# Kernel tuning notes

Measured on AMD Instinct MI355X. Metric: run time of the kernel, lower is better.

Reference implementation:

```python
"""One inference step of a 2-layer hybrid decoder trunk with Hymba-style parallel head groups.

Each layer: sandwich RMSNorm around (i) a token-mixing sub-layer whose single combined input
projection feeds four parallel mixers (multi-scale causal pooling | Conformer convolution module |
chunked causal spatial-gating MLP | short gated convolution), concatenated into one output
projection, and (ii) a dense squared-ReLU MLP. Prompt and sample requests share all weights.

Inputs:
  x_prompt    (BATCH, SEQ, D_MODEL)          positions 0..SEQ-1 (new sequences)
  x_sample    (DEC_BATCH, DEC_SEQ, D_MODEL)  positions PAST_LEN..PAST_LEN+DEC_SEQ-1
  state_pool  (DEPTH, DEC_BATCH, POOL_BUF, GROUP_WIDTH)       last 15 pooling-mixer input rows
  state_conv  (DEPTH, DEC_BATCH, CONV_WIDTH-1, GROUP_WIDTH)   last 30 GLU outputs (depthwise conv input)
  state_short (DEPTH, DEC_BATCH, SHORT_WIDTH-1, GROUP_WIDTH)  last 2 gated rows C*h (short conv input)
  weights with a leading DEPTH axis.
Returns the tuple
  (y_prompt (BATCH, SEQ, D_MODEL),
   y_sample (DEC_BATCH, DEC_SEQ, D_MODEL),
   new_pool_prompt  (DEPTH, BATCH, 15, 256),      new_pool_sample  (DEPTH, DEC_BATCH, 15, 256),
   new_conv_prompt  (DEPTH, BATCH, 30, 256),      new_conv_sample  (DEPTH, DEC_BATCH, 30, 256),
   new_short_prompt (DEPTH, BATCH, 2, 256),       new_short_sample (DEPTH, DEC_BATCH, 2, 256),
   chunk_v_sample   (DEPTH, DEC_BATCH, DEC_SEQ, 256))  normalised v rows opening the new 128-chunk
"""
import jax, jax.numpy as jnp
from jax import lax

D_MODEL = 1024
BATCH = 8
SEQ = 2048
DEPTH = 2
DEC_BATCH = 128
DEC_SEQ = 4
PAST_LEN = 16384

MIX_WIDTH = D_MODEL
N_MIXERS = 4
GROUP_WIDTH = MIX_WIDTH // N_MIXERS
N_SUB = 4
SUB_DIM = GROUP_WIDTH // N_SUB
POOL_WINDOWS = (2, 4, 8, 16)
POOL_BUF = max(POOL_WINDOWS) - 1
CONV_WIDTH = 31
SHORT_WIDTH = 3
CHUNK = 128
D_FF = 4 * D_MODEL
EPS = 1e-6
IN_WIDTH = GROUP_WIDTH * (1 + 2 + 2 + 3)


def rms_norm(x, g):
    xf = x.astype(jnp.float32)
    y = xf * lax.rsqrt(jnp.mean(xf * xf, axis=-1, keepdims=True) + EPS)
    return (y * g.astype(jnp.float32)).astype(x.dtype)


def layer_norm(x, g, b):
    xf = x.astype(jnp.float32)
    mu = jnp.mean(xf, axis=-1, keepdims=True)
    xc = xf - mu
    var = jnp.mean(xc * xc, axis=-1, keepdims=True)
    y = xc * lax.rsqrt(var + EPS) * g.astype(jnp.float32) + b.astype(jnp.float32)
    return y.astype(x.dtype)


def causal_depthwise_conv(x, buf, w):
    """x (B,T,C), buf (B,K-1,C) previous inputs, w (K,C); y[t] = sum_k w[k] * in[t-K+1+k]."""
    ext = jnp.concatenate([buf.astype(x.dtype), x], axis=1)
    k = w.shape[0]
    y = lax.conv_general_dilated(ext, w.astype(ext.dtype)[:, None, :], window_strides=(1,),
                                 padding="VALID", dimension_numbers=("NWC", "WIO", "NWC"),
                                 feature_group_count=x.shape[-1])
    return y, ext[:, ext.shape[1] - (k - 1):]


def pool_mixer(a, buf, pos0, w_pool, scale):
    """Multi-scale trailing mean pooling minus identity, per-group linear map, per-channel scale.
    a (B,T,256), buf (B,15,256), w_pool (4,64,64), scale (256,)."""
    bn, t, _ = a.shape
    p = POOL_BUF
    ext = jnp.concatenate([buf.astype(jnp.float32), a.astype(jnp.float32)], axis=1)
    cs = jnp.concatenate([jnp.zeros((bn, 1, GROUP_WIDTH), jnp.float32),
                          jnp.cumsum(ext, axis=1)], axis=1)
    pos = pos0 + jnp.arange(t)
    cur = ext[:, p:]
    outs = []
    for gi, w in enumerate(POOL_WINDOWS):
        sl = slice(gi * SUB_DIM, (gi + 1) * SUB_DIM)
        win_sum = cs[:, p + 1:p + 1 + t, sl] - cs[:, p + 1 - w:p + 1 - w + t, sl]
        cnt = jnp.minimum(w, pos + 1).astype(jnp.float32)[None, :, None]
        outs.append(win_sum / cnt - cur[..., sl])
    d = jnp.stack(outs, axis=2)
    y = jnp.einsum("btgc,gcd->btgd", d, w_pool.astype(jnp.float32)).reshape(bn, t, GROUP_WIDTH)
    y = y * scale.astype(jnp.float32)
    return y.astype(a.dtype), ext[:, ext.shape[1] - p:].astype(a.dtype)


def conformer_conv(z, buf, conv_w, conv_b, ln_g, ln_b):
    """GLU -> causal depthwise conv (31) -> per-head LayerNorm -> swish. z (B,T,512)."""
    p, gate = jnp.split(z, 2, axis=-1)
    g = p * jax.nn.sigmoid(gate)
    c, new_buf = causal_depthwise_conv(g, buf, conv_w)
    c = c + conv_b
    bn, t, _ = c.shape
    c = layer_norm(c.reshape(bn, t, N_SUB, SUB_DIM), ln_g.reshape(N_SUB, SUB_DIM),
                   ln_b.reshape(N_SUB, SUB_DIM))
    return jax.nn.silu(c).reshape(bn, t, GROUP_WIDTH), new_buf


def chunk_spatial_gating(z, ln_g, ln_b, w_s, b_s):
    """u * (W_s v + b) within 128-aligned chunks, W_s lower-triangular per head. z (B,T,512).
    The first local row is a chunk start (positions 0 and PAST_LEN are multiples of CHUNK)."""
    bn, t, _ = z.shape
    u, v = jnp.split(z, 2, axis=-1)
    v = layer_norm(v.reshape(bn, t, N_SUB, SUB_DIM), ln_g.reshape(N_SUB, SUB_DIM),
                   ln_b.reshape(N_SUB, SUB_DIM))
    n_chunks = -(-t // CHUNK)
    pad = n_chunks * CHUNK - t
    vp = jnp.pad(v, ((0, 0), (0, pad), (0, 0), (0, 0))).reshape(bn, n_chunks, CHUNK, N_SUB, SUB_DIM)
    mask = jnp.tril(jnp.ones((CHUNK, CHUNK), dtype=bool))
    w_causal = jnp.where(mask[None], w_s, jnp.zeros((), w_s.dtype))
    s = jnp.einsum("hts,bnshd->bnthd", w_causal, vp) + jnp.transpose(b_s)[None, None, :, :, None]
    s = s.reshape(bn, n_chunks * CHUNK, N_SUB, SUB_DIM)[:, :t].reshape(bn, t, GROUP_WIDTH)
    return u * s, v.reshape(bn, t, GROUP_WIDTH)


def short_gated_conv(z, buf, w):
    """B * conv3(C * h), z (B,T,768) = [B | C | h]."""
    bg, cg, h = jnp.split(z, 3, axis=-1)
    c, new_buf = causal_depthwise_conv(cg * h, buf, w)
    return bg * c, new_buf


def decoder_layer(x, pos0, pool_buf, conv_buf, short_buf, g_mix_pre, g_mix_post, g_ffn_pre,
                  g_ffn_post, w_in, w_out, w_pool, pool_scale, conv_w, conv_b, conv_ln_g,
                  conv_ln_b, sgu_ln_g, sgu_ln_b, sgu_w, sgu_b, short_w, w_up, w_down):
    gw = GROUP_WIDTH
    h = rms_norm(x, g_mix_pre)
    z = h @ w_in
    y_a, nb_pool = pool_mixer(z[..., :gw], pool_buf, pos0, w_pool, pool_scale)
    y_b, nb_conv = conformer_conv(z[..., gw:3 * gw], conv_buf, conv_w, conv_b, conv_ln_g, conv_ln_b)
    y_c, v_rows = chunk_spatial_gating(z[..., 3 * gw:5 * gw], sgu_ln_g, sgu_ln_b, sgu_w, sgu_b)
    y_d, nb_short = short_gated_conv(z[..., 5 * gw:], short_buf, short_w)
    o = jnp.concatenate([y_a, y_b, y_c, y_d], axis=-1) @ w_out
    x = x + rms_norm(o, g_mix_post)
    f = rms_norm(x, g_ffn_pre)
    f = jnp.square(jax.nn.relu(f @ w_up)) @ w_down
    x = x + rms_norm(f, g_ffn_post)
    return x, nb_pool, nb_conv, nb_short, v_rows


def setup_inputs(seed: int = 0) -> dict:
    key = jax.random.key(seed)
    ks = jax.random.split(key, 24)

    def nrm(k, shape, scale):
        return jax.random.normal(k, shape, jnp.float32) * scale

    return {
        "x_prompt": nrm(ks[0], (BATCH, SEQ, D_MODEL), 1.0),
        "x_sample": nrm(ks[1], (DEC_BATCH, DEC_SEQ, D_MODEL), 1.0),
        "state_pool": nrm(ks[2], (DEPTH, DEC_BATCH, POOL_BUF, GROUP_WIDTH), 1.0),
        "state_conv": nrm(ks[3], (DEPTH, DEC_BATCH, CONV_WIDTH - 1, GROUP_WIDTH), 0.5),
        "state_short": nrm(ks[4], (DEPTH, DEC_BATCH, SHORT_WIDTH - 1, GROUP_WIDTH), 1.0),
        "norm_mix_pre": 1.0 + nrm(ks[5], (DEPTH, D_MODEL), 0.1),
        "norm_mix_post": 1.0 + nrm(ks[6], (DEPTH, D_MODEL), 0.1),
        "norm_ffn_pre": 1.0 + nrm(ks[7], (DEPTH, D_MODEL), 0.1),
        "norm_ffn_post": 1.0 + nrm(ks[8], (DEPTH, D_MODEL), 0.1),
        "w_in": nrm(ks[9], (DEPTH, D_MODEL, IN_WIDTH), D_MODEL ** -0.5),
        "w_out": nrm(ks[10], (DEPTH, MIX_WIDTH, D_MODEL), MIX_WIDTH ** -0.5),
        "w_pool": nrm(ks[11], (DEPTH, N_SUB, SUB_DIM, SUB_DIM), SUB_DIM ** -0.5),
        "pool_scale": 1.0 + nrm(ks[12], (DEPTH, GROUP_WIDTH), 0.1),
        "conv_w": nrm(ks[13], (DEPTH, CONV_WIDTH, GROUP_WIDTH), CONV_WIDTH ** -0.5),
        "conv_b": nrm(ks[14], (DEPTH, GROUP_WIDTH), 0.01),
        "conv_ln_g": 1.0 + nrm(ks[15], (DEPTH, GROUP_WIDTH), 0.1),
        "conv_ln_b": nrm(ks[16], (DEPTH, GROUP_WIDTH), 0.01),
        "sgu_ln_g": 1.0 + nrm(ks[17], (DEPTH, GROUP_WIDTH), 0.1),
        "sgu_ln_b": nrm(ks[18], (DEPTH, GROUP_WIDTH), 0.01),
        "sgu_w": nrm(ks[19], (DEPTH, N_SUB, CHUNK, CHUNK), CHUNK ** -0.5),
        "sgu_b": 1.0 + nrm(ks[20], (DEPTH, N_SUB, CHUNK), 0.1),
        "short_w": nrm(ks[21], (DEPTH, SHORT_WIDTH, GROUP_WIDTH), SHORT_WIDTH ** -0.5),
        "w_ffn_up": nrm(ks[22], (DEPTH, D_MODEL, D_FF), D_MODEL ** -0.5),
        "w_ffn_down": nrm(ks[23], (DEPTH, D_FF, D_MODEL), D_FF ** -0.5),
    }


def reference(x_prompt, x_sample, state_pool, state_conv, state_short, norm_mix_pre,
              norm_mix_post, norm_ffn_pre, norm_ffn_post, w_in, w_out, w_pool, pool_scale,
              conv_w, conv_b, conv_ln_g, conv_ln_b, sgu_ln_g, sgu_ln_b, sgu_w, sgu_b, short_w,
              w_ffn_up, w_ffn_down):
    bp = x_prompt.shape[0]
    yp = x_prompt
    ys = x_sample
    pool_p, pool_s, conv_p, conv_s, short_p, short_s, v_s = [], [], [], [], [], [], []
    for l in range(DEPTH):
        params = (norm_mix_pre[l], norm_mix_post[l], norm_ffn_pre[l], norm_ffn_post[l], w_in[l],
                  w_out[l], w_pool[l], pool_scale[l], conv_w[l], conv_b[l], conv_ln_g[l],
                  conv_ln_b[l], sgu_ln_g[l], sgu_ln_b[l], sgu_w[l], sgu_b[l], short_w[l],
                  w_ffn_up[l], w_ffn_down[l])
        yp, pa, pb, pd, _ = decoder_layer(
            yp, 0,
            jnp.zeros((bp, POOL_BUF, GROUP_WIDTH), yp.dtype),
            jnp.zeros((bp, CONV_WIDTH - 1, GROUP_WIDTH), yp.dtype),
            jnp.zeros((bp, SHORT_WIDTH - 1, GROUP_WIDTH), yp.dtype),
            *params)
        ys, sa, sb, sd, sv = decoder_layer(ys, PAST_LEN, state_pool[l], state_conv[l],
                                           state_short[l], *params)
        pool_p.append(pa); pool_s.append(sa)
        conv_p.append(pb); conv_s.append(sb)
        short_p.append(pd); short_s.append(sd)
        v_s.append(sv)
    return (yp, ys, jnp.stack(pool_p), jnp.stack(pool_s), jnp.stack(conv_p), jnp.stack(conv_s),
            jnp.stack(short_p), jnp.stack(short_s), jnp.stack(v_s))
```

## Files before the change

### kernel.hip

```cpp
#include <hip/hip_runtime.h>
#include <hip/hip_cooperative_groups.h>
#include <cstdio>
#include <cstdint>
namespace pg8 {
#define PG8_LAS __attribute__((address_space(3)))
typedef unsigned short bf16_t;
typedef short bf16x8 __attribute__((ext_vector_type(8)));
typedef float f32x4 __attribute__((ext_vector_type(4)));
typedef unsigned u32x4 __attribute__((ext_vector_type(4)));
constexpr int BM = 256, BK = 64, HALF = 128, HTB = HALF * BK * 2  , STAGE_BYTES = 8 * HTB, NXCD = 8, WGM = 8;

__host__ __device__ __forceinline__ int lds_byte(int r, int c) { const int st = (r >> 4) * 2 + (c >> 5), rr = r & 15, cc = c & 31, ob = rr * 64 + cc * 2; return st * 1024 + (ob ^ (((ob >> 9) & 1) << 5)); }
__host__ __device__ __forceinline__ void stage_rc(int b, int& R, int& C) { const int st = b / 1024, sb = b % 1024, swz = sb ^ (((sb >> 9) & 1) << 5); R = (st >> 1) * 16 + swz / 64; C = (st & 1) * 32 + (swz % 64) / 2; }
__host__ __device__ __forceinline__ int perm32(int rho) { const int n = rho >> 4, i = rho & 15; return 8 * (i >> 2) + 4 * n + (i & 3); }

struct Unit { int pm, pn; };
struct Gemm { const bf16_t* A; const bf16_t* Bt; int M, N, K; };

struct StaticOrder {
    int nM, nN, nwg, G, c;
    __host__ __device__ void init(int M, int N, int G_, int c_) { nM = M / BM; nN = N / BM; nwg = nM * nN; G = G_; c = c_; }
    __host__ __device__ bool next(int i, Unit& u) const {
        const long L = (long)i * G + c; if (L >= nwg) return false;
        int wgid = (int)L; { const int q = nwg / NXCD, r = nwg % NXCD, xcd = wgid % NXCD, off = wgid / NXCD; wgid = (xcd < r ? xcd * (q + 1) : r * (q + 1) + (xcd - r) * q) + off; }
        const int nig = WGM * nN, gid = wgid / nig, fm = gid * WGM, gsz = (nM - fm) < WGM ? (nM - fm) : WGM;
        u.pm = fm + ((wgid % nig) % gsz); u.pn = (wgid % nig) / gsz; return true;
    }
    __device__ __forceinline__ void a_ready(const Unit&) const {}
    __device__ __forceinline__ void done(const Unit&) const {}
};

__device__ __forceinline__ unsigned cvt_pk_bf16(float lo, float hi) { unsigned r; asm volatile("v_cvt_pk_bf16_f32 %0, %1, %2" : "=v"(r) : "v"(lo), "v"(hi)); return r; }
__device__ __forceinline__ float relu_sq(float x) { float r; asm volatile("v_max_f32 %0, 0, %1" : "=v"(r) : "v"(x)); return r * r; }
template <int ACT  > struct EpiBf16 {
    static constexpr bool PERM = true, AFTER_DRAIN = false;
    bf16_t* O; int ldc;
    __device__ __forceinline__ void operator()(const f32x4 (&acc)[2][2][4][2], const Unit& u, int wr, int wc, int fr, int fq) const {
        const int row0 = u.pm * BM + wr * 64 + fr; const int col0 = u.pn * BM + wc * 32 + 8 * fq;
#pragma unroll
        for (int ai = 0; ai < 2; ++ai)
#pragma unroll
            for (int m = 0; m < 4; ++m) { bf16_t* rowp = O + (size_t)(row0 + ai * HALF + m * 16) * ldc + col0;
#pragma unroll
                for (int bj = 0; bj < 2; ++bj) { f32x4 v0 = acc[ai][bj][m][0], v1 = acc[ai][bj][m][1];
                    if (ACT == 1) {
#pragma unroll
                        for (int e = 0; e < 4; ++e) { v0[e] = relu_sq(v0[e]); v1[e] = relu_sq(v1[e]); } }
                    u32x4 w; w.x = cvt_pk_bf16(v0[0], v0[1]); w.y = cvt_pk_bf16(v0[2], v0[3]); w.z = cvt_pk_bf16(v1[0], v1[1]); w.w = cvt_pk_bf16(v1[2], v1[3]);
// ... 119 lines not shown
#undef PG8_BAR
#undef PG8_SCHED
}
}

namespace cg = cooperative_groups;
#define LAS __attribute__((address_space(3)))
typedef unsigned short bf16;
typedef unsigned v4u __attribute__((ext_vector_type(4)));
typedef unsigned v2u __attribute__((ext_vector_type(2)));
typedef float f32x4 __attribute__((ext_vector_type(4)));
typedef short bf16x8 __attribute__((ext_vector_type(8)));

constexpr int NWAVES = 8;
constexpr int DM = 1024, FF = 4096, INW = 2048, GW = 256;
constexpr int MP = 16384, MS = 512, MT = MP + MS;
constexpr int SEQ = 2048, NBP = 8, NSB = 128, ST = 4, DEPTH = 2;
constexpr float EPS = 1e-6f;
constexpr size_t MiB = 1u << 20;
constexpr size_t WS_SGUW = 1 * MiB;
constexpr size_t WS_W = 2 * MiB, W_LAYER = 22 * MiB, W_IN = 0, W_OUT = 4 * MiB, W_UP = 6 * MiB, W_DN = 14 * MiB;
constexpr size_t WS_XN = 46 * MiB, WS_O = 79 * MiB, WS_H = 112 * MiB, WS_Z = 112 * MiB, WS_CAT = 178 * MiB, WS_X = 244 * MiB  , WS_END = 246 * MiB;
constexpr int CW_SEAM = 4096, SEAM_BANK = 4096;
constexpr int LDS_BYTES = 147456;
constexpr int MISC_OFF = LDS_BYTES - 256;
constexpr size_t WS_CTL = 0, CTL_ZERO_BYTES = 128 * 1024;
constexpr int WAVE_SCR = 17408;
constexpr size_t OUT_Y = 0;
constexpr size_t OUT_POOL_P = (size_t)MT * DM;
constexpr size_t OUT_POOL_S = OUT_POOL_P + (size_t)DEPTH * NBP * 15 * GW;
constexpr size_t OUT_CONV_P = OUT_POOL_S + (size_t)DEPTH * NSB * 15 * GW;
constexpr size_t OUT_CONV_S = OUT_CONV_P + (size_t)DEPTH * NBP * 30 * GW;
constexpr size_t OUT_SHORT_P = OUT_CONV_S + (size_t)DEPTH * NSB * 30 * GW;
constexpr size_t OUT_SHORT_S = OUT_SHORT_P + (size_t)DEPTH * NBP * 2 * GW;
constexpr size_t OUT_V_S = OUT_SHORT_S + (size_t)DEPTH * NSB * 2 * GW;
constexpr size_t OUT_END = OUT_V_S + (size_t)DEPTH * NSB * ST * GW;

__device__ __forceinline__ float bf2f(bf16 b) { return __uint_as_float(((unsigned)b) << 16); }
__device__ __forceinline__ unsigned f2bf(float f) { unsigned u = __float_as_uint(f); return (u + 0x7fffu + ((u >> 16) & 1u)) >> 16; }
__device__ __forceinline__ unsigned pk2(float lo, float hi) { return f2bf(lo) | (f2bf(hi) << 16); }
template <int CTRL, int ROWMASK> __device__ __forceinline__ float dpp_get(float v) { return __int_as_float(__builtin_amdgcn_update_dpp(0, __float_as_int(v), CTRL, ROWMASK, 0xF, false)); }
__device__ __forceinline__ float sum8(float v) { v += dpp_get<0xB1, 0xF>(v); v += dpp_get<0x4E, 0xF>(v); v += dpp_get<0x141, 0xF>(v); return v; }
__device__ __forceinline__ float wave_sum(float v) {
    v = sum8(v); v += dpp_get<0x140, 0xF>(v); v += dpp_get<0x142, 0xA>(v); v += dpp_get<0x143, 0xC>(v);
    return __int_as_float(__builtin_amdgcn_readlane(__float_as_int(v), 63));
}
__device__ __forceinline__ void unpack8(const v4u w, float (&f)[8]) {
    f[0] = __uint_as_float(w.x << 16); f[1] = __uint_as_float(w.x & 0xffff0000u); f[2] = __uint_as_float(w.y << 16); f[3] = __uint_as_float(w.y & 0xffff0000u);
    f[4] = __uint_as_float(w.z << 16); f[5] = __uint_as_float(w.z & 0xffff0000u); f[6] = __uint_as_float(w.w << 16); f[7] = __uint_as_float(w.w & 0xffff0000u); }
__device__ __forceinline__ v4u pack8(const float (&f)[8]) { v4u w; w.x = pg8::cvt_pk_bf16(f[0], f[1]); w.y = pg8::cvt_pk_bf16(f[2], f[3]); w.z = pg8::cvt_pk_bf16(f[4], f[5]); w.w = pg8::cvt_pk_bf16(f[6], f[7]); return w; }
__device__ __forceinline__ v4u ld16(const bf16* p) { return *(const v4u*)p; }
__device__ __forceinline__ float sigm(float x) { return 1.f / (1.f + __expf(-x)); }
#define LDS_WAIT() asm volatile("s_waitcnt lgkmcnt(0)" ::: "memory")

__device__ __forceinline__ void transpose_item(const float* __restrict__ W, int K, int N, bf16* __restrict__ WT, const float* __restrict__ gk, LAS float* scr, int item, int lane) {
    const int nblk = N / 32, kb = item / nblk, nb = item % nblk, k0 = 64 * kb, n0 = 32 * nb;
#pragma unroll 8
    for (int i = 0; i < 32; ++i) { const int kk = 2 * i + (lane >> 5); float v = W[(size_t)(k0 + kk) * N + n0 + (lane & 31)]; if (gk) v *= gk[k0 + kk]; scr[kk * 33 + (lane & 31)] = v; }
    LDS_WAIT();
    const int c = lane & 7;
#pragma unroll
    for (int j = 0; j < 4; ++j) { const int n = (lane >> 3) + 8 * j; const LAS float* s = scr + (8 * c) * 33 + n;
        v4u o; o.x = pk2(s[0 * 33], s[1 * 33]); o.y = pk2(s[2 * 33], s[3 * 33]); o.z = pk2(s[4 * 33], s[5 * 33]); o.w = pk2(s[6 * 33], s[7 * 33]);
        *(v4u*)(WT + (size_t)(n0 + n) * K + k0 + 8 * c) = o; }
    LDS_WAIT();
}
struct TrDesc { const float* W; bf16* WT; const float* gk; int K, N, k0, n0; };
// ... 56 lines not shown
        so += (o[j].x * o[j].x + o[j].y * o[j].y) + (o[j].z * o[j].z + o[j].w * o[j].w); }
    const float rs = rsqrtf(wave_sum(so) * (1.f / DM) + EPS); float s1 = 0.f;
    f32x4* Xr = (f32x4*)Xrow + lane;
#pragma unroll
    for (int j = 0; j < 4; ++j) { f32x4 x = r.x[j] + o[j] * rs * gg[j]; r.x[j] = x; s1 += (x.x * x.x + x.y * x.y) + (x.z * x.z + x.w * x.w); Xr[64 * j] = x; }
    if (write_xn) { const float r1 = rsqrtf(wave_sum(s1) * (1.f / DM) + EPS); v2u* o8 = (v2u*)xnrow + lane;
#pragma unroll
        for (int j = 0; j < 4; ++j) { v2u w; w.x = pg8::cvt_pk_bf16(r.x[j].x * r1, r.x[j].y * r1); w.y = pg8::cvt_pk_bf16(r.x[j].z * r1, r.x[j].w * r1); o8[64 * j] = w; } }
}

template <bool SAMPLE>
__device__ __forceinline__ void pool_unit(const bf16* __restrict__ Z, bf16* __restrict__ CAT, const float* __restrict__ state, float* __restrict__ newp,
                                          int seq, int t0, int nrows, int g, int lane) {
    const int c = g * 64 + lane, w = 2 << g;
    const size_t rowbase = SAMPLE ? (size_t)MP + (size_t)seq * ST : (size_t)seq * SEQ;
    const bf16* zc = Z + rowbase * INW + c;
    const float* st = state + (size_t)seq * 15 * GW + c;
#define POOL_A(e) ((e) >= 0 ? bf2f(zc[(size_t)(e) * INW]) : (SAMPLE ? st[(15 + (e)) * GW] : 0.f))
    float S = 0.f;
    for (int j = 1; j < w; ++j) S += POOL_A(t0 - j);
#pragma unroll 4
    for (int t = t0; t < t0 + nrows; ++t) {
        const float a = POOL_A(t); S += a;
        const float cnt = SAMPLE ? (float)w : (float)(t + 1 < w ? t + 1 : w);
        CAT[(rowbase + t) * DM + c] = (bf16)f2bf(S / cnt - a);
        const int e = t - w + 1; S -= POOL_A(e);
    }
    const int T = SAMPLE ? ST : SEQ;
    if (t0 + nrows == T) {
        for (int j = 0; j < 15; ++j) { const int e = T - 15 + j; newp[((size_t)seq * 15 + j) * GW + c] = POOL_A(e); }
    }
#undef POOL_A
}
template <bool SAMPLE>
__device__ __forceinline__ void short_unit(const bf16* __restrict__ Z, bf16* __restrict__ CAT, const float* __restrict__ state, float* __restrict__ news,
                                           const float* __restrict__ sw, int seq, int t0, int nrows, int h, int lane) {
    const int c = h * 64 + lane;
    const size_t rowbase = SAMPLE ? (size_t)MP + (size_t)seq * ST : (size_t)seq * SEQ;
    const bf16* zc = Z + rowbase * INW + c;
    const float* st = state + (size_t)seq * 2 * GW + c;
    const float w0 = sw[c], w1 = sw[GW + c], w2 = sw[2 * GW + c];
#define SH_E(e) ((e) >= 0 ? bf2f(zc[(size_t)(e) * INW + 1536]) * bf2f(zc[(size_t)(e) * INW + 1792]) : (SAMPLE ? st[(2 + (e)) * GW] : 0.f))
    float e2 = SH_E(t0 - 2), e1 = SH_E(t0 - 1);
#pragma unroll 4
    for (int t = t0; t < t0 + nrows; ++t) {
        const float e0 = SH_E(t); const float bg = bf2f(zc[(size_t)t * INW + 1280]);
        CAT[(rowbase + t) * DM + 768 + c] = (bf16)f2bf(bg * (w0 * e2 + w1 * e1 + w2 * e0));
        e2 = e1; e1 = e0;
    }
    const int T = SAMPLE ? ST : SEQ;
    if (t0 + nrows == T) { news[((size_t)seq * 2 + 0) * GW + c] = e2; news[((size_t)seq * 2 + 1) * GW + c] = e1; }
#undef SH_E
}
template <bool SAMPLE>
__device__ __forceinline__ void conv_unit(const bf16* __restrict__ Z, bf16* __restrict__ CAT, const float* __restrict__ state, float* __restrict__ newc,
                                          const float* __restrict__ cw, const float* __restrict__ cb, const float* __restrict__ lg, const float* __restrict__ lb,
                                          int seq, int t0, int nrows, int h, LAS float* gL, int lane) {
    const int c = h * 64 + lane;
    const size_t rowbase = SAMPLE ? (size_t)MP + (size_t)seq * ST : (size_t)seq * SEQ;
    const bf16* zc = Z + rowbase * INW + c;
    bf16* oc = CAT + rowbase * DM + 256 + c;
    const int T = SAMPLE ? ST : SEQ;
    const bool last = (t0 + nrows == T);
    const int nin = nrows + 30;
#pragma unroll 4
    for (int r = 0; r < nin; ++r) { const int s = t0 - 30 + r; float gs = 0.f;
        if (s >= 0) { const unsigned off = (unsigned)s * INW; const float p = bf2f(zc[off + 256]), gt = bf2f(zc[off + 512]); gs = p * sigm(gt); }
        else if (SAMPLE) gs = state[((size_t)seq * 30 + 30 + s) * GW + c];
        if (last && s >= T - 30) newc[((size_t)seq * 30 + (s - (T - 30))) * GW + c] = gs;
        gL[r * 64 + lane] = gs; }
    LDS_WAIT();
    float wk[31];
#pragma unroll
    for (int k = 0; k < 31; ++k) wk[k] = cw[k * GW + c];
    const float bias = cb[c], gg = lg[c], bb = lb[c];
#pragma unroll 1
    for (int tq = 0; tq < nrows; tq += 4) {
        float acc[4] = {bias, bias, bias, bias};
#pragma unroll
        for (int r = 0; r < 34; ++r) { const float gv = gL[(tq + r) * 64 + lane];
#pragma unroll
            for (int q = 0; q < 4; ++q) { const int k = r - q; if (k >= 0 && k <= 30) acc[q] += wk[k] * gv; } }
#pragma unroll
        for (int q = 0; q < 4; ++q) { const float cv = acc[q];
            const float mean = wave_sum(cv) * (1.f / 64.f); const float d = cv - mean;
            const float var = wave_sum(d * d) * (1.f / 64.f);
            const float y = d * rsqrtf(var + EPS) * gg + bb;
            oc[(unsigned)(t0 + tq + q) * DM] = (bf16)f2bf(y * sigm(y)); }
    }
    LDS_WAIT();
}
template <int W>
__device__ __forceinline__ void pool_unit_p(const bf16* __restrict__ Z, bf16* __restrict__ CAT, float* __restrict__ newp, int seq, int t0, int g, int lane) {
    const int rr = lane >> 3, cg = lane & 7, c0 = g * 64 + cg * 8, tb = t0 + rr * 8;
    const size_t rowbase = (size_t)seq * SEQ;
    const bf16* zb = Z + (rowbase + tb) * INW + c0;
    v4u raw[W + 7];
#pragma unroll
    for (int j = 0; j < W + 7; ++j) { const int dj = j - (W - 1); raw[j] = (tb + dj >= 0) ? ld16(zb + (long)dj * INW) : (v4u){0u, 0u, 0u, 0u}; }
    float S[8];
#pragma unroll
    for (int i = 0; i < 8; ++i) S[i] = 0.f;
#pragma unroll
    for (int j = 0; j < W - 1; ++j) { float f[8]; unpack8(raw[j], f);
#pragma unroll
        for (int i = 0; i < 8; ++i) S[i] += f[i]; }
    bf16* ob = CAT + (rowbase + tb) * DM + c0;
    const bool lastseg = (t0 + 64 == SEQ);
#pragma unroll
    for (int j = 0; j < 8; ++j) { float a[8], o[8], od[8]; unpack8(raw[j + W - 1], a); unpack8(raw[j], od);
        const int t = tb + j; const float inv = 1.f / (float)(t + 1 < W ? t + 1 : W);
#pragma unroll
        for (int i = 0; i < 8; ++i) { S[i] += a[i]; o[i] = S[i] * inv - a[i]; S[i] -= od[i]; }
        *(v4u*)(ob + j * DM) = pack8(o);
        if (lastseg && t >= SEQ - 15) { float* np = newp + ((size_t)seq * 15 + (t - (SEQ - 15))) * GW + c0; *(f32x4*)np = (f32x4){a[0], a[1], a[2], a[3]}; *(f32x4*)(np + 4) = (f32x4){a[4], a[5], a[6], a[7]}; }
    }
}
__device__ __forceinline__ void short_unit_p(const bf16* __restrict__ Z, bf16* __restrict__ CAT, float* __restrict__ news, const float* __restrict__ sw, int seq, int t0, int h, int lane) {
    const int rr = lane >> 3, cg = lane & 7, c0 = h * 64 + cg * 8, tb = t0 + rr * 8;
    const size_t rowbase = (size_t)seq * SEQ;
    const bf16* zb = Z + (rowbase + tb) * INW + c0;
    v4u Bv[8], Cv[10], Hv[10];
#pragma unroll
    for (int j = 0; j < 10; ++j) { const int dj = j - 2; const bool ok = (tb + dj >= 0);
        Cv[j] = ok ? ld16(zb + (long)dj * INW + 1536) : (v4u){0u, 0u, 0u, 0u}; Hv[j] = ok ? ld16(zb + (long)dj * INW + 1792) : (v4u){0u, 0u, 0u, 0u};
        if (j >= 2) Bv[j - 2] = ld16(zb + (long)dj * INW + 1280); }
    float w0[8], w1[8], w2[8];
#pragma unroll
    for (int i = 0; i < 8; ++i) { w0[i] = sw[c0 + i]; w1[i] = sw[GW + c0 + i]; w2[i] = sw[2 * GW + c0 + i]; }
    float e2[8], e1[8];
    { float c[8], hh[8]; unpack8(Cv[0], c); unpack8(Hv[0], hh);
#pragma unroll
      for (int i = 0; i < 8; ++i) e2[i] = c[i] * hh[i];
      unpack8(Cv[1], c); unpack8(Hv[1], hh);
#pragma unroll
      for (int i = 0; i < 8; ++i) e1[i] = c[i] * hh[i]; }
    bf16* ob = CAT + (rowbase + tb) * DM + 768 + c0;
#pragma unroll
    for (int j = 0; j < 8; ++j) { float c[8], hh[8], b[8], o[8]; unpack8(Cv[j + 2], c); unpack8(Hv[j + 2], hh); unpack8(Bv[j], b);
#pragma unroll
        for (int i = 0; i < 8; ++i) { const float e0 = c[i] * hh[i]; o[i] = b[i] * (w0[i] * e2[i] + w1[i] * e1[i] + w2[i] * e0); e2[i] = e1[i]; e1[i] = e0; }
        *(v4u*)(ob + j * DM) = pack8(o); }
    if (t0 + 64 == SEQ && rr == 7) { float* np = news + (size_t)seq * 2 * GW + c0;
        *(f32x4*)np = (f32x4){e2[0], e2[1], e2[2], e2[3]}; *(f32x4*)(np + 4) = (f32x4){e2[4], e2[5], e2[6], e2[7]};
        *(f32x4*)(np + GW) = (f32x4){e1[0], e1[1], e1[2], e1[3]}; *(f32x4*)(np + GW + 4) = (f32x4){e1[4], e1[5], e1[6], e1[7]}; }
}
__device__ __forceinline__ void conv_unit_p(const bf16* __restrict__ Z, bf16* __restrict__ CAT, float* __restrict__ newc,
                                            const float* __restrict__ cw, const float* __restrict__ cb, const float* __restrict__ lg, const float* __restrict__ lb,
                                            int seq, int t0, int h, LAS float* gL, int lane) {
    const int rr = lane >> 3, cg = lane & 7, c0 = h * 64 + cg * 8;
    const size_t rowbase = (size_t)seq * SEQ;
    const bool last = (t0 + 32 == SEQ);
    { v4u pv[8], gv[8];
#pragma unroll
      for (int j = 0; j < 8; ++j) { const int r = 8 * j + rr, sx = t0 - 30 + r; const bool ok = (sx >= 0 && r < 62);
          const bf16* zp = Z + (rowbase + (ok ? sx : 0)) * INW + c0;
          pv[j] = ok ? ld16(zp + 256) : (v4u){0u, 0u, 0u, 0u}; gv[j] = ok ? ld16(zp + 512) : (v4u){0u, 0u, 0u, 0u}; }
#pragma unroll
      for (int j = 0; j < 8; ++j) { const int r = 8 * j + rr, sx = t0 - 30 + r; float p[8], gt[8]; unpack8(pv[j], p); unpack8(gv[j], gt);
#pragma unroll
          for (int i = 0; i < 8; ++i) p[i] = p[i] * sigm(gt[i]);
          if (r < 62) { *(LAS f32x4*)(gL + r * 64 + cg * 8) = (f32x4){p[0], p[1], p[2], p[3]}; *(LAS f32x4*)(gL + r * 64 + cg * 8 + 4) = (f32x4){p[4], p[5], p[6], p[7]}; }
          if (last && sx >= SEQ - 30 && r < 62) { float* np = newc + ((size_t)seq * 30 + (sx - (SEQ - 30))) * GW + c0; *(f32x4*)np = (f32x4){p[0], p[1], p[2], p[3]}; *(f32x4*)(np + 4) = (f32x4){p[4], p[5], p[6], p[7]}; } }
    }
    LDS_WAIT();
    const int c = h * 64 + lane;
    float wk[31];
#pragma unroll
    for (int k = 0; k < 31; ++k) wk[k] = cw[k * GW + c];
    const float bias = cb[c], gg = lg[c], bb = lb[c];
#pragma unroll 1
    for (int tq = 0; tq < 32; tq += 4) {
        float acc[4] = {bias, bias, bias, bias};
#pragma unroll
        for (int r = 0; r < 34; ++r) { const float gvv = gL[(tq + r) * 64 + lane];
#pragma unroll
            for (int q = 0; q < 4; ++q) { const int k = r - q; if (k >= 0 && k <= 30) acc[q] += wk[k] * gvv; } }
        float y[4];
#pragma unroll
        for (int q = 0; q < 4; ++q) { const float cv = acc[q];
            const float mean = wave_sum(cv) * (1.f / 64.f); const float d = cv - mean;
            const float var = wave_sum(d * d) * (1.f / 64.f);
            const float yy = d * rsqrtf(var + EPS) * gg + bb; y[q] = yy * sigm(yy); }
        LDS_WAIT();
#pragma unroll
        for (int q = 0; q < 4; ++q) gL[(tq + q) * 64 + lane] = y[q];
    }
    LDS_WAIT();
    bf16* ob = CAT + (rowbase + t0) * DM + 256 + c0;
#pragma unroll
    for (int j = 0; j < 4; ++j) { const int r = 8 * j + rr; const f32x4 a = *(const LAS f32x4*)(gL + r * 64 + cg * 8), b = *(const LAS f32x4*)(gL + r * 64 + cg * 8 + 4);
        const float o[8] = {a[0], a[1], a[2], a[3], b[0], b[1], b[2], b[3]}; *(v4u*)(ob + r * DM) = pack8(o); }
    LDS_WAIT();
}
__device__ __forceinline__ int sgu_swz(int c, int chunk) { return (chunk ^ ((c & 15) ^ (c >> 4))) << 3; }
__device__ __forceinline__ void sgu_unit(const bf16* __restrict__ Z, bf16* __restrict__ CAT, const bf16* __restrict__ Wb, const float* __restrict__ lg, const float* __restrict__ lb,
                                         const float* __restrict__ sb, int chunk, int h, LAS bf16* vT, int lane) {
    const size_t r0 = (size_t)chunk * 128;
    { const int rr = lane >> 3, cg = lane & 7, c0 = h * 64 + cg * 8;
      float gg[8], bb[8];
#pragma unroll
      for (int i = 0; i < 8; ++i) { gg[i] = lg[c0 + i]; bb[i] = lb[c0 + i]; }
#pragma unroll 1
      for (int jh = 0; jh < 16; jh += 8) {
          v4u raw[8];
#pragma unroll
          for (int j = 0; j < 8; ++j) raw[j] = ld16(Z + (r0 + 8 * (jh + j) + rr) * INW + 1024 + c0);
#pragma unroll
          for (int j = 0; j < 8; ++j) { float x[8]; unpack8(raw[j], x);
              float sm = ((x[0] + x[1]) + (x[2] + x[3])) + ((x[4] + x[5]) + (x[6] + x[7])); const float mean = sum8(sm) * (1.f / 64.f);
              float q = 0.f;
#pragma unroll
              for (int i = 0; i < 8; ++i) { x[i] -= mean; q += x[i] * x[i]; }
              const float rstd = rsqrtf(sum8(q) * (1.f / 64.f) + EPS);
#pragma unroll
              for (int i = 0; i < 8; ++i) { const int cl = cg * 8 + i; vT[cl * 128 + sgu_swz(cl, jh + j) + rr] = (bf16)f2bf(x[i] * rstd * gg[i] + bb[i]); } }
      }
    }
    LDS_WAIT();
    const int fr = lane & 15, fq = lane >> 4;
#pragma unroll 1
    for (int mt = 0; mt < 8; ++mt) {
        f32x4 acc[4];
#pragma unroll
        for (int nt = 0; nt < 4; ++nt) acc[nt] = (f32x4){0.f, 0.f, 0.f, 0.f};
        const int nks = (mt * 16 + 15) / 32 + 1;
        const int t = mt * 16 + fr;
        v2u uv[4];
#pragma unroll
        for (int nt = 0; nt < 4; ++nt) uv[nt] = *(const v2u*)(Z + (r0 + t) * INW + 768 + h * 64 + nt * 16 + 4 * fq);
        const float bt = sb[h * 128 + t];
#pragma unroll 1
        for (int ks = 0; ks < nks; ++ks) {
            const bf16x8 wf = *(const bf16x8*)(Wb + ((size_t)(h * 128 + t) * 128 + ks * 32 + fq * 8));
#pragma unroll
            for (int nt = 0; nt < 4; ++nt) { const int cl = nt * 16 + fr; const bf16x8 vf = *(const LAS bf16x8*)(vT + cl * 128 + sgu_swz(cl, ks * 4 + fq));
                acc[nt] = __builtin_amdgcn_mfma_f32_16x16x32_bf16(vf, wf, acc[nt], 0, 0, 0); }
        }
#pragma unroll
        for (int nt = 0; nt < 4; ++nt) { const float u0 = __uint_as_float(uv[nt].x << 16), u1 = __uint_as_float(uv[nt].x & 0xffff0000u), u2 = __uint_as_float(uv[nt].y << 16), u3 = __uint_as_float(uv[nt].y & 0xffff0000u);
            v2u w; w.x = pg8::cvt_pk_bf16(u0 * (acc[nt][0] + bt), u1 * (acc[nt][1] + bt)); w.y = pg8::cvt_pk_bf16(u2 * (acc[nt][2] + bt), u3 * (acc[nt][3] + bt));
            *(v2u*)(CAT + (r0 + t) * DM + 512 + h * 64 + nt * 16 + 4 * fq) = w; }
    }
    LDS_WAIT();
}
__device__ __forceinline__ void sgu_sample_unit(const bf16* __restrict__ Z, bf16* __restrict__ CAT, const float* __restrict__ Wf, const float* __restrict__ lg, const float* __restrict__ lb,
                                                const float* __restrict__ sb, float* __restrict__ vout, int seq, int h, int lane) {
    const int c = h * 64 + lane; const size_t rowbase = (size_t)MP + (size_t)seq * ST;
    const float gg = lg[c], bb = lb[c];
    float vn[ST];
#pragma unroll
    for (int t = 0; t < ST; ++t) { const float v = bf2f(Z[(rowbase + t) * INW + 1024 + c]); const float mean = wave_sum(v) * (1.f / 64.f); const float d = v - mean; const float var = wave_sum(d * d) * (1.f / 64.f);
        vn[t] = d * rsqrtf(var + EPS) * gg + bb; vout[((size_t)seq * ST + t) * GW + c] = vn[t]; }
#pragma unroll
    for (int t = 0; t < ST; ++t) { float sv = sb[h * 128 + t];
#pragma unroll
        for (int s = 0; s <= t; ++s) sv += Wf[((size_t)h * 128 + t) * 128 + s] * vn[s];
        const float u = bf2f(Z[(rowbase + t) * INW + 768 + c]);
        CAT[(rowbase + t) * DM + 512 + c] = (bf16)f2bf(u * sv); }
}

#define XB_TMO      128
#define XB_XCNT(j)  (256  + 64 * (j))
#define XB_XSUB(j)  (1280 + 64 * (j))
#define XB_XGEN(j)  (2304 + 64 * (j))
#define XB_TOP      3328
#define XB_TOPGEN   3392
#define XCD_BAR_WORDS 3456
#define XB_SPIN_CAP (1u << 18)

__device__ __forceinline__ unsigned xb_ld(unsigned* p)              { return __hip_atomic_load(p, __ATOMIC_RELAXED, __HIP_MEMORY_SCOPE_AGENT); }
__device__ __forceinline__ unsigned xb_add(unsigned* p, unsigned v) { return __hip_atomic_fetch_add(p, v, __ATOMIC_RELAXED, __HIP_MEMORY_SCOPE_AGENT); }
__device__ __forceinline__ unsigned xb_xcc_id() { return (unsigned)__builtin_amdgcn_s_getreg((3 << 11) | 20) & 0xFu; }
// ... 167 lines not shown
                }
              }
            }
#undef TR_DECODE
            for (int m = gw; m < MT; m += NGW) rms_row_to_bf16(m < MP ? args.in[0] + (size_t)m * DM : args.in[1] + (size_t)(m - MP) * DM, XN + (size_t)m * DM, lane);
            for (int e = bx * (NWAVES * 64) + tid; e < DEPTH * 4 * 128 * 128; e += G * NWAVES * 64) { const int t = (e >> 7) & 127, s = e & 127; SGW[e] = (bf16)(s <= t ? f2bf(args.in[19][e]) : 0u); }
        } else {
            const int l = (ph - 1) / 7, k = (ph - 1) - 7 * l;
            unsigned char* wl = ws + WS_W + (size_t)l * W_LAYER;
            if (k == 0 || k == 2 || k == 5) {
                const bf16* A = (const bf16*)(ws + (k == 0 ? WS_XN : k == 2 ? WS_CAT : WS_H));
                const bf16* Bt = (const bf16*)(wl + (k == 0 ? W_IN : k == 2 ? W_OUT : W_DN));
                bf16* O = (bf16*)(ws + (k == 0 ? WS_Z : WS_O));
                const int N = k == 0 ? INW : DM, K = k == 5 ? FF : DM;
                pg8::Gemm g{A, Bt, MP, N, K}; pg8::StaticOrder S; S.init(MP, N, G, bx);
                pg8::EpiBf16<0> E{O, N};
                pg8::gemm_phase<pg8::EpiBf16<0>, pg8::StaticOrder, true, true>(lds, g, S, E, tid);
                if (k == 0) { for (int j = bx; j < (MS / 64) * (INW / 64); j += G) small_gemm_tile<4, 0, DM>(lds, A, Bt, O, N, MP + ((j >> 5) & 7) * 64, SMALL_TN(j, INW / 64) * 64, tid); }
                else { for (int j = bx; j < (MS / 64) * (DM / 32); j += G) { if (k == 2) small_gemm_tile<2, 0, DM>(lds, A, Bt, O, N, MP + ((j >> 5) & 7) * 64, SMALL_TN(j, DM / 32) * 32, tid); else small_gemm_tile<2, 0, FF>(lds, A, Bt, O, N, MP + ((j >> 5) & 7) * 64, SMALL_TN(j, DM / 32) * 32, tid); } }
            } else if (k == 4) {
                pg8::Gemm g{(const bf16*)(ws + WS_XN), (const bf16*)(wl + W_UP), MP, FF, DM}; pg8::StaticOrder S; S.init(MP, FF, G, bx);
                pg8::EpiBf16<1> E{(bf16*)(ws + WS_H), FF};
                pg8::gemm_phase<pg8::EpiBf16<1>, pg8::StaticOrder, true, true>(lds, g, S, E, tid);
                for (int j = bx; j < (MS / 64) * (FF / 64); j += G) small_gemm_tile<4, 1, DM>(lds, (const bf16*)(ws + WS_XN), (const bf16*)(wl + W_UP), (bf16*)(ws + WS_H), FF, MP + ((j >> 5) & 7) * 64, SMALL_TN(j, FF / 64) * 64, tid);
            } else if (k == 1) {
                const int vcu = (G % 8 == 0) ? (bx % 8) * (G / 8) + bx / 8 : bx; const int gw = vcu * NWAVES + wave, NGW = G * NWAVES;
                LAS float* scr = (LAS float*)(lds + wave * WAVE_SCR);
                const bf16* ZB = (const bf16*)(ws + WS_Z); bf16* CAT = (bf16*)(ws + WS_CAT); const bf16* SGW = (const bf16*)(ws + WS_SGUW) + (size_t)l * 4 * 128 * 128;
                float* out = args.out;
                constexpr int NU_SGU = 512, NU_CONV = 2048, NU_SEG = 1024, NU_SMP = 2048, NU = NU_SGU + NU_CONV + 2 * NU_SEG + NU_SMP;
#pragma unroll 1
                for (int ui = 0; ui * NGW < NU; ++ui) {
                    const int u = ui * NGW + ((ui & 1) ? NGW - 1 - gw : gw);
                    if (u >= NU) continue;
                    int lane = tid & 63; asm volatile("" : "+v"(lane));
                    if (u < NU_SGU) { sgu_unit(ZB, CAT, SGW, args.in[17] + (size_t)l * GW, args.in[18] + (size_t)l * GW, args.in[20] + (size_t)l * 4 * 128, u >> 2, u & 3, (LAS bf16*)scr, lane); continue; }
                    int r = u - NU_SGU;
                    if (r < NU_CONV) { const int seg = r >> 2, h = r & 3, seq = seg >> 6, t0 = (seg & 63) * 32;
                        conv_unit_p(ZB, CAT, out + OUT_CONV_P + (size_t)l * NBP * 30 * GW, args.in[13] + (size_t)l * 31 * GW, args.in[14] + (size_t)l * GW, args.in[15] + (size_t)l * GW, args.in[16] + (size_t)l * GW, seq, t0, h, scr, lane);
                        continue; }
                    r -= NU_CONV;
                    if (r < 2 * NU_SEG) { const int ty = r / NU_SEG, q = r % NU_SEG, seg = q >> 2, h = q & 3, seq = seg >> 5, t0 = (seg & 31) * 64;
                        if (ty == 0) { float* np = out + OUT_POOL_P + (size_t)l * NBP * 15 * GW;
                            if (h == 0) pool_unit_p<2>(ZB, CAT, np, seq, t0, h, lane); else if (h == 1) pool_unit_p<4>(ZB, CAT, np, seq, t0, h, lane);
                            else if (h == 2) pool_unit_p<8>(ZB, CAT, np, seq, t0, h, lane); else pool_unit_p<16>(ZB, CAT, np, seq, t0, h, lane); }
                        else short_unit_p(ZB, CAT, out + OUT_SHORT_P + (size_t)l * NBP * 2 * GW, args.in[21] + (size_t)l * 3 * GW, seq, t0, h, lane);
                        continue; }
                    r -= 2 * NU_SEG;
                    { const int ty = r >> 9, q = r & 511, seq = q >> 2, h = q & 3;
// ... 64 lines not shown
```

Baseline: 1.137 ms.

## Pad Z row stride, restructure conv LayerNorm, preload SGU weights, rebalance mixer units

```diff
diff --git a/kernel.hip b/kernel.hip
--- a/kernel.hip
+++ b/kernel.hip
@@ -32,6 +32,7 @@
 
 __device__ __forceinline__ unsigned cvt_pk_bf16(float lo, float hi) { unsigned r; asm volatile("v_cvt_pk_bf16_f32 %0, %1, %2" : "=v"(r) : "v"(lo), "v"(hi)); return r; }
 __device__ __forceinline__ float relu_sq(float x) { float r; asm volatile("v_max_f32 %0, 0, %1" : "=v"(r) : "v"(x)); return r * r; }
+__device__ __forceinline__ void st16_wt(void* p, u32x4 v) { asm volatile("global_store_dwordx4 %0, %1, off sc1" :: "v"(p), "v"(v) : "memory"); }
 template <int ACT  > struct EpiBf16 {
     static constexpr bool PERM = true, AFTER_DRAIN = false;
     bf16_t* O; int ldc;
@@ -181,13 +182,14 @@
 
 constexpr int NWAVES = 8;
 constexpr int DM = 1024, FF = 4096, INW = 2048, GW = 256;
+constexpr int ZP = INW + 64;
 constexpr int MP = 16384, MS = 512, MT = MP + MS;
 constexpr int SEQ = 2048, NBP = 8, NSB = 128, ST = 4, DEPTH = 2;
 constexpr float EPS = 1e-6f;
 constexpr size_t MiB = 1u << 20;
 constexpr size_t WS_SGUW = 1 * MiB;
 constexpr size_t WS_W = 2 * MiB, W_LAYER = 22 * MiB, W_IN = 0, W_OUT = 4 * MiB, W_UP = 6 * MiB, W_DN = 14 * MiB;
-constexpr size_t WS_XN = 46 * MiB, WS_O = 79 * MiB, WS_H = 112 * MiB, WS_Z = 112 * MiB, WS_CAT = 178 * MiB, WS_X = 244 * MiB  , WS_END = 246 * MiB;
+constexpr size_t WS_XN = 46 * MiB, WS_O = 79 * MiB, WS_H = 112 * MiB, WS_Z = 112 * MiB, WS_CAT = 182 * MiB, WS_X = 244 * MiB  , WS_END = 246 * MiB;
 constexpr int CW_SEAM = 4096, SEAM_BANK = 4096;
 constexpr int LDS_BYTES = 147456;
 constexpr int MISC_OFF = LDS_BYTES - 256;
@@ -217,7 +219,7 @@
     f[4] = __uint_as_float(w.z << 16); f[5] = __uint_as_float(w.z & 0xffff0000u); f[6] = __uint_as_float(w.w << 16); f[7] = __uint_as_float(w.w & 0xffff0000u); }
 __device__ __forceinline__ v4u pack8(const float (&f)[8]) { v4u w; w.x = pg8::cvt_pk_bf16(f[0], f[1]); w.y = pg8::cvt_pk_bf16(f[2], f[3]); w.z = pg8::cvt_pk_bf16(f[4], f[5]); w.w = pg8::cvt_pk_bf16(f[6], f[7]); return w; }
 __device__ __forceinline__ v4u ld16(const bf16* p) { return *(const v4u*)p; }
-__device__ __forceinline__ float sigm(float x) { return 1.f / (1.f + __expf(-x)); }
+__device__ __forceinline__ float sigm(float x) { return __builtin_amdgcn_rcpf(1.f + __builtin_amdgcn_exp2f(-1.44269504f * x)); }
 #define LDS_WAIT() asm volatile("s_waitcnt lgkmcnt(0)" ::: "memory")
 
 __device__ __forceinline__ void transpose_item(const float* __restrict__ W, int K, int N, bf16* __restrict__ WT, const float* __restrict__ gk, LAS float* scr, int item, int lane) {
@@ -304,9 +306,9 @@
                                           int seq, int t0, int nrows, int g, int lane) {
     const int c = g * 64 + lane, w = 2 << g;
     const size_t rowbase = SAMPLE ? (size_t)MP + (size_t)seq * ST : (size_t)seq * SEQ;
-    const bf16* zc = Z + rowbase * INW + c;
+    const bf16* zc = Z + rowbase * ZP + c;
     const float* st = state + (size_t)seq * 15 * GW + c;
-#define POOL_A(e) ((e) >= 0 ? bf2f(zc[(size_t)(e) * INW]) : (SAMPLE ? st[(15 + (e)) * GW] : 0.f))
+#define POOL_A(e) ((e) >= 0 ? bf2f(zc[(size_t)(e) * ZP]) : (SAMPLE ? st[(15 + (e)) * GW] : 0.f))
     float S = 0.f;
     for (int j = 1; j < w; ++j) S += POOL_A(t0 - j);
 #pragma unroll 4
@@ -327,14 +329,14 @@
                                            const float* __restrict__ sw, int seq, int t0, int nrows, int h, int lane) {
     const int c = h * 64 + lane;
     const size_t rowbase = SAMPLE ? (size_t)MP + (size_t)seq * ST : (size_t)seq * SEQ;
-    const bf16* zc = Z + rowbase * INW + c;
+    const bf16* zc = Z + rowbase * ZP + c;
     const float* st = state + (size_t)seq * 2 * GW + c;
     const float w0 = sw[c], w1 = sw[GW + c], w2 = sw[2 * GW + c];
-#define SH_E(e) ((e) >= 0 ? bf2f(zc[(size_t)(e) * INW + 1536]) * bf2f(zc[(size_t)(e) * INW + 1792]) : (SAMPLE ? st[(2 + (e)) * GW] : 0.f))
+#define SH_E(e) ((e) >= 0 ? bf2f(zc[(size_t)(e) * ZP + 1536]) * bf2f(zc[(size_t)(e) * ZP + 1792]) : (SAMPLE ? st[(2 + (e)) * GW] : 0.f))
     float e2 = SH_E(t0 - 2), e1 = SH_E(t0 - 1);
 #pragma unroll 4
     for (int t = t0; t < t0 + nrows; ++t) {
-        const float e0 = SH_E(t); const float bg = bf2f(zc[(size_t)t * INW + 1280]);
+        const float e0 = SH_E(t); const float bg = bf2f(zc[(size_t)t * ZP + 1280]);
         CAT[(rowbase + t) * DM + 768 + c] = (bf16)f2bf(bg * (w0 * e2 + w1 * e1 + w2 * e0));
         e2 = e1; e1 = e0;
     }
@@ -348,14 +350,14 @@
                                           int seq, int t0, int nrows, int h, LAS float* gL, int lane) {
     const int c = h * 64 + lane;
     const size_t rowbase = SAMPLE ? (size_t)MP + (size_t)seq * ST : (size_t)seq * SEQ;
-    const bf16* zc = Z + rowbase * INW + c;
+    const bf16* zc = Z + rowbase * ZP + c;
     bf16* oc = CAT + rowbase * DM + 256 + c;
     const int T = SAMPLE ? ST : SEQ;
     const bool last = (t0 + nrows == T);
     const int nin = nrows + 30;
 #pragma unroll 4
     for (int r = 0; r < nin; ++r) { const int s = t0 - 30 + r; float gs = 0.f;
-        if (s >= 0) { const unsigned off = (unsigned)s * INW; const float p = bf2f(zc[off + 256]), gt = bf2f(zc[off + 512]); gs = p * sigm(gt); }
+        if (s >= 0) { const unsigned off = (unsigned)s * ZP; const float p = bf2f(zc[off + 256]), gt = bf2f(zc[off + 512]); gs = p * sigm(gt); }
         else if (SAMPLE) gs = state[((size_t)seq * 30 + 30 + s) * GW + c];
         if (last && s >= T - 30) newc[((size_t)seq * 30 + (s - (T - 30))) * GW + c] = gs;
         gL[r * 64 + lane] = gs; }
@@ -384,10 +386,10 @@
 __device__ __forceinline__ void pool_unit_p(const bf16* __restrict__ Z, bf16* __restrict__ CAT, float* __restrict__ newp, int seq, int t0, int g, int lane) {
     const int rr = lane >> 3, cg = lane & 7, c0 = g * 64 + cg * 8, tb = t0 + rr * 8;
     const size_t rowbase = (size_t)seq * SEQ;
-    const bf16* zb = Z + (rowbase + tb) * INW + c0;
+    const bf16* zb = Z + (rowbase + tb) * ZP + c0;
     v4u raw[W + 7];
 #pragma unroll
-    for (int j = 0; j < W + 7; ++j) { const int dj = j - (W - 1); raw[j] = (tb + dj >= 0) ? ld16(zb + (long)dj * INW) : (v4u){0u, 0u, 0u, 0u}; }
+    for (int j = 0; j < W + 7; ++j) { const int dj = j - (W - 1); raw[j] = (tb + dj >= 0) ? ld16(zb + (long)dj * ZP) : (v4u){0u, 0u, 0u, 0u}; }
     float S[8];
 #pragma unroll
     for (int i = 0; i < 8; ++i) S[i] = 0.f;
@@ -409,12 +411,12 @@
 __device__ __forceinline__ void short_unit_p(const bf16* __restrict__ Z, bf16* __restrict__ CAT, float* __restrict__ news, const float* __restrict__ sw, int seq, int t0, int h, int lane) {
     const int rr = lane >> 3, cg = lane & 7, c0 = h * 64 + cg * 8, tb = t0 + rr * 8;
     const size_t rowbase = (size_t)seq * SEQ;
-    const bf16* zb = Z + (rowbase + tb) * INW + c0;
+    const bf16* zb = Z + (rowbase + tb) * ZP + c0;
     v4u Bv[8], Cv[10], Hv[10];
 #pragma unroll
     for (int j = 0; j < 10; ++j) { const int dj = j - 2; const bool ok = (tb + dj >= 0);
-        Cv[j] = ok ? ld16(zb + (long)dj * INW + 1536) : (v4u){0u, 0u, 0u, 0u}; Hv[j] = ok ? ld16(zb + (long)dj * INW + 1792) : (v4u){0u, 0u, 0u, 0u};
-        if (j >= 2) Bv[j - 2] = ld16(zb + (long)dj * INW + 1280); }
+        Cv[j] = ok ? ld16(zb + (long)dj * ZP + 1536) : (v4u){0u, 0u, 0u, 0u}; Hv[j] = ok ? ld16(zb + (long)dj * ZP + 1792) : (v4u){0u, 0u, 0u, 0u};
+        if (j >= 2) Bv[j - 2] = ld16(zb + (long)dj * ZP + 1280); }
     float w0[8], w1[8], w2[8];
 #pragma unroll
     for (int i = 0; i < 8; ++i) { w0[i] = sw[c0 + i]; w1[i] = sw[GW + c0 + i]; w2[i] = sw[2 * GW + c0 + i]; }
@@ -444,7 +446,7 @@
     { v4u pv[8], gv[8];
 #pragma unroll
       for (int j = 0; j < 8; ++j) { const int r = 8 * j + rr, sx = t0 - 30 + r; const bool ok = (sx >= 0 && r < 62);
-          const bf16* zp = Z + (rowbase + (ok ? sx : 0)) * INW + c0;
+          const bf16* zp = Z + (rowbase + (ok ? sx : 0)) * ZP + c0;
           pv[j] = ok ? ld16(zp + 256) : (v4u){0u, 0u, 0u, 0u}; gv[j] = ok ? ld16(zp + 512) : (v4u){0u, 0u, 0u, 0u}; }
 #pragma unroll
       for (int j = 0; j < 8; ++j) { const int r = 8 * j + rr, sx = t0 - 30 + r; float p[8], gt[8]; unpack8(pv[j], p); unpack8(gv[j], gt);
@@ -458,7 +460,7 @@
     float wk[31];
 #pragma unroll
     for (int k = 0; k < 31; ++k) wk[k] = cw[k * GW + c];
-    const float bias = cb[c], gg = lg[c], bb = lb[c];
+    const float bias = cb[c];
 #pragma unroll 1
     for (int tq = 0; tq < 32; tq += 4) {
         float acc[4] = {bias, bias, bias, bias};
@@ -466,21 +468,26 @@
         for (int r = 0; r < 34; ++r) { const float gvv = gL[(tq + r) * 64 + lane];
 #pragma unroll
             for (int q = 0; q < 4; ++q) { const int k = r - q; if (k >= 0 && k <= 30) acc[q] += wk[k] * gvv; } }
-        float y[4];
-#pragma unroll
-        for (int q = 0; q < 4; ++q) { const float cv = acc[q];
-            const float mean = wave_sum(cv) * (1.f / 64.f); const float d = cv - mean;
-            const float var = wave_sum(d * d) * (1.f / 64.f);
-            const float yy = d * rsqrtf(var + EPS) * gg + bb; y[q] = yy * sigm(yy); }
         LDS_WAIT();
 #pragma unroll
-        for (int q = 0; q < 4; ++q) gL[(tq + q) * 64 + lane] = y[q];
-    }
-    LDS_WAIT();
+        for (int q = 0; q < 4; ++q) gL[(tq + q) * 64 + lane] = acc[q];
+    }
+    LDS_WAIT();
+    float gg[8], bb[8];
+#pragma unroll
+    for (int i = 0; i < 8; ++i) { gg[i] = lg[c0 + i]; bb[i] = lb[c0 + i]; }
     bf16* ob = CAT + (rowbase + t0) * DM + 256 + c0;
 #pragma unroll
     for (int j = 0; j < 4; ++j) { const int r = 8 * j + rr; const f32x4 a = *(const LAS f32x4*)(gL + r * 64 + cg * 8), b = *(const LAS f32x4*)(gL + r * 64 + cg * 8 + 4);
-        const float o[8] = {a[0], a[1], a[2], a[3], b[0], b[1], b[2], b[3]}; *(v4u*)(ob + r * DM) = pack8(o); }
+        float x[8] = {a[0], a[1], a[2], a[3], b[0], b[1], b[2], b[3]};
+        const float mean = sum8(((x[0] + x[1]) + (x[2] + x[3])) + ((x[4] + x[5]) + (x[6] + x[7]))) * (1.f / 64.f);
+        float q = 0.f;
+#pragma unroll
+        for (int i = 0; i < 8; ++i) { x[i] -= mean; q += x[i] * x[i]; }
+        const float rstd = rsqrtf(sum8(q) * (1.f / 64.f) + EPS);
+#pragma unroll
+        for (int i = 0; i < 8; ++i) { const float yy = x[i] * rstd * gg[i] + bb[i]; x[i] = yy * sigm(yy); }
+        *(v4u*)(ob + r * DM) = pack8(x); }
     LDS_WAIT();
 }
 __device__ __forceinline__ int sgu_swz(int c, int chunk) { return (chunk ^ ((c & 15) ^ (c >> 4))) << 3; }
@@ -495,7 +502,7 @@
       for (int jh = 0; jh < 16; jh += 8) {
           v4u raw[8];
 #pragma unroll
-          for (int j = 0; j < 8; ++j) raw[j] = ld16(Z + (r0 + 8 * (jh + j) + rr) * INW + 1024 + c0);
+          for (int j = 0; j < 8; ++j) raw[j] = ld16(Z + (r0 + 8 * (jh + j) + rr) * ZP + 1024 + c0);
 #pragma unroll
           for (int j = 0; j < 8; ++j) { float x[8]; unpack8(raw[j], x);
               float sm = ((x[0] + x[1]) + (x[2] + x[3])) + ((x[4] + x[5]) + (x[6] + x[7])); const float mean = sum8(sm) * (1.f / 64.f);
@@ -509,23 +516,26 @@
     }
     LDS_WAIT();
     const int fr = lane & 15, fq = lane >> 4;
-#pragma unroll 1
+    bf16x8 wf[8][4];
+#pragma unroll
+    for (int mt = 0; mt < 8; ++mt)
+#pragma unroll
+        for (int ks = 0; ks < 4; ++ks) if (ks * 32 <= mt * 16 + 15) wf[mt][ks] = *(const bf16x8*)(Wb + ((size_t)(h * 128 + mt * 16 + fr) * 128 + ks * 32 + fq * 8));
+#pragma unroll
     for (int mt = 0; mt < 8; ++mt) {
         f32x4 acc[4];
 #pragma unroll
         for (int nt = 0; nt < 4; ++nt) acc[nt] = (f32x4){0.f, 0.f, 0.f, 0.f};
-        const int nks = (mt * 16 + 15) / 32 + 1;
         const int t = mt * 16 + fr;
         v2u uv[4];
 #pragma unroll
-        for (int nt = 0; nt < 4; ++nt) uv[nt] = *(const v2u*)(Z + (r0 + t) * INW + 768 + h * 64 + nt * 16 + 4 * fq);
+        for (int nt = 0; nt < 4; ++nt) uv[nt] = *(const v2u*)(Z + (r0 + t) * ZP + 768 + h * 64 + nt * 16 + 4 * fq);
         const float bt = sb[h * 128 + t];
-#pragma unroll 1
-        for (int ks = 0; ks < nks; ++ks) {
-            const bf16x8 wf = *(const bf16x8*)(Wb + ((size_t)(h * 128 + t) * 128 + ks * 32 + fq * 8));
+#pragma unroll
+        for (int ks = 0; ks < 4; ++ks) if (ks * 32 <= mt * 16 + 15) {
 #pragma unroll
             for (int nt = 0; nt < 4; ++nt) { const int cl = nt * 16 + fr; const bf16x8 vf = *(const LAS bf16x8*)(vT + cl * 128 + sgu_swz(cl, ks * 4 + fq));
-                acc[nt] = __builtin_amdgcn_mfma_f32_16x16x32_bf16(vf, wf, acc[nt], 0, 0, 0); }
+                acc[nt] = __builtin_amdgcn_mfma_f32_16x16x32_bf16(vf, wf[mt][ks], acc[nt], 0, 0, 0); }
         }
 #pragma unroll
         for (int nt = 0; nt < 4; ++nt) { const float u0 = __uint_as_float(uv[nt].x << 16), u1 = __uint_as_float(uv[nt].x & 0xffff0000u), u2 = __uint_as_float(uv[nt].y << 16), u3 = __uint_as_float(uv[nt].y & 0xffff0000u);
@@ -540,13 +550,13 @@
     const float gg = lg[c], bb = lb[c];
     float vn[ST];
 #pragma unroll
-    for (int t = 0; t < ST; ++t) { const float v = bf2f(Z[(rowbase + t) * INW + 1024 + c]); const float mean = wave_sum(v) * (1.f / 64.f); const float d = v - mean; const float var = wave_sum(d * d) * (1.f / 64.f);
+    for (int t = 0; t < ST; ++t) { const float v = bf2f(Z[(rowbase + t) * ZP + 1024 + c]); const float mean = wave_sum(v) * (1.f / 64.f); const float d = v - mean; const float var = wave_sum(d * d) * (1.f / 64.f);
         vn[t] = d * rsqrtf(var + EPS) * gg + bb; vout[((size_t)seq * ST + t) * GW + c] = vn[t]; }
 #pragma unroll
     for (int t = 0; t < ST; ++t) { float sv = sb[h * 128 + t];
 #pragma unroll
         for (int s = 0; s <= t; ++s) sv += Wf[((size_t)h * 128 + t) * 128 + s] * vn[s];
-        const float u = bf2f(Z[(rowbase + t) * INW + 768 + c]);
+        const float u = bf2f(Z[(rowbase + t) * ZP + 768 + c]);
         CAT[(rowbase + t) * DM + 512 + c] = (bf16)f2bf(u * sv); }
 }
 
@@ -744,9 +754,9 @@
                 bf16* O = (bf16*)(ws + (k == 0 ? WS_Z : WS_O));
                 const int N = k == 0 ? INW : DM, K = k == 5 ? FF : DM;
                 pg8::Gemm g{A, Bt, MP, N, K}; pg8::StaticOrder S; S.init(MP, N, G, bx);
-                pg8::EpiBf16<0> E{O, N};
+                pg8::EpiBf16<0> E{O, k == 0 ? ZP : N};
                 pg8::gemm_phase<pg8::EpiBf16<0>, pg8::StaticOrder, true, true>(lds, g, S, E, tid);
-                if (k == 0) { for (int j = bx; j < (MS / 64) * (INW / 64); j += G) small_gemm_tile<4, 0, DM>(lds, A, Bt, O, N, MP + ((j >> 5) & 7) * 64, SMALL_TN(j, INW / 64) * 64, tid); }
+                if (k == 0) { for (int j = bx; j < (MS / 64) * (INW / 64); j += G) small_gemm_tile<4, 0, DM>(lds, A, Bt, O, ZP, MP + ((j >> 5) & 7) * 64, SMALL_TN(j, INW / 64) * 64, tid); }
                 else { for (int j = bx; j < (MS / 64) * (DM / 32); j += G) { if (k == 2) small_gemm_tile<2, 0, DM>(lds, A, Bt, O, N, MP + ((j >> 5) & 7) * 64, SMALL_TN(j, DM / 32) * 32, tid); else small_gemm_tile<2, 0, FF>(lds, A, Bt, O, N, MP + ((j >> 5) & 7) * 64, SMALL_TN(j, DM / 32) * 32, tid); } }
             } else if (k == 4) {
                 pg8::Gemm g{(const bf16*)(ws + WS_XN), (const bf16*)(wl + W_UP), MP, FF, DM}; pg8::StaticOrder S; S.init(MP, FF, G, bx);
@@ -760,9 +770,12 @@
                 float* out = args.out;
                 constexpr int NU_SGU = 512, NU_CONV = 2048, NU_SEG = 1024, NU_SMP = 2048, NU = NU_SGU + NU_CONV + 2 * NU_SEG + NU_SMP;
 #pragma unroll 1
-                for (int ui = 0; ui * NGW < NU; ++ui) {
-                    const int u = ui * NGW + ((ui & 1) ? NGW - 1 - gw : gw);
-                    if (u >= NU) continue;
+                for (int ui = 0; ; ++ui) {
+                    int u;
+                    if (NGW != 2048) { u = ui * NGW + gw; if (u >= NU) break; }
+                    else { if (ui >= 4) break;
+                        if (gw < 512) { if (ui == 0) u = gw; else if (ui == 1) u = NU_SGU + 1536 + gw; else break; }
+                        else { const int g5 = gw - 512; if (ui == 0) u = NU_SGU + g5; else { const int sidx = (ui - 1) * 1536 + g5; if (sidx >= 2 * NU_SEG + NU_SMP) break; u = NU_SGU + NU_CONV + sidx; } } }
                     int lane = tid & 63; asm volatile("" : "+v"(lane));
                     if (u < NU_SGU) { sgu_unit(ZB, CAT, SGW, args.in[17] + (size_t)l * GW, args.in[18] + (size_t)l * GW, args.in[20] + (size_t)l * 4 * 128, u >> 2, u & 3, (LAS bf16*)scr, lane); continue; }
                     int r = u - NU_SGU;
```

Result: no change. 1.117 ms (-1.7%).
